# Kernel tuning notes

Hardware: AMD Instinct MI355X
Metric: run time of the kernel (lower is better)

Reference implementation:

```python
import jax, jax.numpy as jnp
from jax import lax
import numpy as np

D_MODEL = 1024
BATCH = 4
SEQ = 8192
DEPTH = 2

N_A = DEPTH // 2
N_B = DEPTH - N_A
MEM_LEN = 256
MEM_HEADS = 4
MEM_DH = D_MODEL // (2 * MEM_HEADS)
MEM_WIDTH = MEM_HEADS * MEM_DH
GLA_HEADS = 4
GLA_DV = D_MODEL // (2 * GLA_HEADS)
GLA_DK = GLA_DV // 2
GLA_QK = GLA_HEADS * GLA_DK
GLA_V = GLA_HEADS * GLA_DV
GLA_RANK = 16
GLA_TAU = 16.0
GLA_CHUNK = 64
NSA_HEADS = 8
NSA_GROUPS = 2
NSA_HPG = NSA_HEADS // NSA_GROUPS
NSA_DH = D_MODEL // (2 * NSA_HEADS)
NSA_WIDTH = NSA_HEADS * NSA_DH
KV_WIDTH = NSA_GROUPS * NSA_DH
CMP_BLOCK = 32
CMP_STRIDE = 16
CMP_HIDDEN = 256
SEL_BLOCK = 64
SEL_TOPN = 16
WINDOW = 512
Q_BLOCK = 128
FFN_DIM = ((8 * D_MODEL // 3 + 127) // 128) * 128
CONV_WIDTH = 3
EPS = 1e-6
A_PROJ = 2 * GLA_QK + 2 * GLA_V + GLA_RANK + MEM_WIDTH
B_PROJ = NSA_WIDTH + 3 * NSA_HEADS + MEM_WIDTH
SHARED_KV_PROJ = 6 * KV_WIDTH


F32 = jnp.float32


def rmsnorm(x, g):
    xf = x.astype(F32)
    y = xf * lax.rsqrt(jnp.mean(xf * xf, axis=-1, keepdims=True) + EPS)
    return y.astype(x.dtype) * g


def split_cols(z, widths):
    idx = [int(i) for i in np.cumsum(widths)[:-1]]
    return jnp.split(z, idx, axis=-1)


def masked_softmax(s, mask):
    s = jnp.where(mask, s.astype(F32), -jnp.inf)
    m = jnp.max(s, axis=-1, keepdims=True)
    m = jnp.where(jnp.isfinite(m), m, 0.0)
    e = jnp.exp(s - m)
    return e / jnp.maximum(jnp.sum(e, axis=-1, keepdims=True), 1e-30)


def alibi_slopes(n):
    return jnp.exp2(-8.0 * jnp.arange(1, n + 1, dtype=F32) / n)


def mem_attend(mq, mem_k, mem_v):
    B, T, _ = mq.shape
    qh = mq.reshape(B, T, MEM_HEADS, MEM_DH) * (MEM_DH ** -0.5)
    s = jnp.einsum('bthd,bmhd->bhtm', qh, mem_k)
    p = jax.nn.softmax(s.astype(F32), axis=-1).astype(mem_v.dtype)
    return jnp.einsum('bhtm,bmhd->bthd', p, mem_v).reshape(B, T, MEM_WIDTH)


def gla_chunked(q, k, v, log_a):
    B, T, H, DK = q.shape
    DV = v.shape[-1]
    C = GLA_CHUNK
    NC = T // C

    def chunks(a):
        return a.astype(F32).reshape(B, NC, C, H, a.shape[-1]).transpose(1, 0, 3, 2, 4)

    causal = jnp.tril(jnp.ones((C, C), dtype=bool))[:, :, None]

    def step(S, inp):
        qc, kc, vc, gc = inp
        b = jnp.cumsum(gc, axis=2)
        b_last = b[:, :, -1:, :]
        o_inter = jnp.einsum('bhtd,bhde->bhte', qc * jnp.exp(b), S)
        decay = jnp.exp(jnp.where(causal, b[:, :, :, None, :] - b[:, :, None, :, :], -jnp.inf))
        attn = jnp.einsum('bhtd,bhsd,bhtsd->bhts', qc, kc, decay)
        o = o_inter + jnp.einsum('bhts,bhse->bhte', attn, vc)
        S = jnp.exp(b_last[:, :, 0, :])[..., None] * S + jnp.einsum('bhsd,bhse->bhde', kc * jnp.exp(b_last - b), vc)
        return S, o

    S0 = jnp.zeros((B, H, DK, DV), F32)
    _, o = lax.scan(step, S0, (chunks(q), chunks(k), chunks(v), chunks(log_a)))
    return o.transpose(1, 0, 3, 2, 4).reshape(B, T, H, DV)


def gla_layer_mix(h, mem_k, mem_v, w_in, w_alpha, b_alpha, g_head, w_out):
    B, T, _ = h.shape
    q, k, v, r, alr, mq = split_cols(h @ w_in, [GLA_QK, GLA_QK, GLA_V, GLA_V, GLA_RANK, MEM_WIDTH])
    q = q.reshape(B, T, GLA_HEADS, GLA_DK) * (GLA_DK ** -0.5)
    k = k.reshape(B, T, GLA_HEADS, GLA_DK)
    v = v.reshape(B, T, GLA_HEADS, GLA_DV)
    log_a = jax.nn.log_sigmoid((alr @ w_alpha + b_alpha).astype(F32)) / GLA_TAU
    log_a = log_a.reshape(B, T, GLA_HEADS, GLA_DK)
    o = gla_chunked(q, k, v, log_a).astype(h.dtype)
    o = rmsnorm(o, g_head).reshape(B, T, GLA_V) * jax.nn.silu(r)
    m = mem_attend(mq, mem_k, mem_v)
    return jnp.concatenate([o, m], axis=-1) @ w_out


def compress_blocks(a, pe, w1, w2):
    B, T, G, DH = a.shape
    n_sub = CMP_BLOCK // CMP_STRIDE
    sub = a.reshape(B, T // CMP_STRIDE, CMP_STRIDE, G, DH)
    ncmp = T // CMP_STRIDE - n_sub + 1
    blocks = jnp.concatenate([sub[:, i:i + ncmp] for i in range(n_sub)], axis=2)
    blocks = blocks + pe[:, None, :]
    flat = blocks.transpose(0, 1, 3, 2, 4).reshape(B, ncmp, G, CMP_BLOCK * DH)
    return jax.nn.gelu(flat @ w1) @ w2


def nsa_shared_kv(x, g_kv, w_kv, pe_k, pe_v, w_ck1, w_ck2, w_cv1, w_cv2):
    B, T, _ = x.shape
    kv = (rmsnorm(x, g_kv) @ w_kv).reshape(B, T, 6, NSA_GROUPS, NSA_DH)
    k_c, v_c, k_s, v_s, k_w, v_w = [kv[:, :, i] for i in range(6)]
    return (compress_blocks(k_c, pe_k, w_ck1, w_ck2), compress_blocks(v_c, pe_v, w_cv1, w_cv2),
            k_s, v_s, k_w, v_w)


def selection_overlap(ncmp, ns):
    cs = jnp.arange(ncmp) * CMP_STRIDE
    ss = jnp.arange(ns) * SEL_BLOCK
    ov = jnp.minimum(cs[:, None] + CMP_BLOCK, ss[None, :] + SEL_BLOCK) - jnp.maximum(cs[:, None], ss[None, :])
    return jnp.clip(ov, 0, None).astype(F32) / CMP_BLOCK


def nsa_attend(q, gates, k_cmp, v_cmp, k_slc, v_slc, k_win, v_win):
    B, T, H, DH = q.shape
    G, HPG = NSA_GROUPS, NSA_HPG
    nqb = T // Q_BLOCK
    ncmp = k_cmp.shape[1]
    ns = T // SEL_BLOCK
    n_sel = min(SEL_TOPN, ns)
    slope = alibi_slopes(H).reshape(G, HPG)[None, None, :, :, None]
    cmp_end = jnp.arange(ncmp) * CMP_STRIDE + CMP_BLOCK - 1
    overlap = selection_overlap(ncmp, ns)

    def to_blocks(a):
        return a.reshape(B, ns, SEL_BLOCK, G, DH).transpose(0, 3, 1, 2, 4)

    ks_b, vs_b = to_blocks(k_slc), to_blocks(v_slc)
    pad = ((0, 0), (WINDOW, 0), (0, 0), (0, 0))
    kw_pad, vw_pad = jnp.pad(k_win, pad), jnp.pad(v_win, pad)
    gather = jax.vmap(jax.vmap(lambda blocks, ix: blocks[ix]))
    sel_off = jnp.arange(SEL_BLOCK)
    win_off = jnp.arange(Q_BLOCK + WINDOW)
    blk = jnp.arange(ns)

    def one_block(inp):
        qi, gi, bi = inp
        t = bi * Q_BLOCK + jnp.arange(Q_BLOCK)
        dist_c = (t[:, None] - cmp_end[None, :])
        s = jnp.einsum('bqghd,bngd->bqghn', qi, k_cmp).astype(F32) - slope * dist_c.astype(F32)[None, :, None, None, :]
        p_c = masked_softmax(s, (dist_c >= 0)[None, :, None, None, :])
        o_c = jnp.einsum('bqghn,bngd->bqghd', p_c.astype(v_cmp.dtype), v_cmp)
        cur = t // SEL_BLOCK
        imp = jnp.einsum('bqghn,nj->bqgj', p_c, overlap)
        valid = (blk[None, :] <= cur[:, None])[None, :, None, :]
        forced = ((blk[None, :] == 0) | (blk[None, :] == cur[:, None]) | (blk[None, :] == cur[:, None] - 1))[None, :, None, :]
        imp = jnp.where(forced, jnp.inf, jnp.where(valid, imp, -jnp.inf))
        _, idx = lax.top_k(imp, n_sel)
        idx = idx.transpose(0, 2, 1, 3)
        kg = gather(ks_b, idx).reshape(B, G, Q_BLOCK, n_sel * SEL_BLOCK, DH)
        vg = gather(vs_b, idx).reshape(B, G, Q_BLOCK, n_sel * SEL_BLOCK, DH)
        pos = (idx[..., None] * SEL_BLOCK + sel_off).reshape(B, G, Q_BLOCK, n_sel * SEL_BLOCK)
        dist_s = (t[None, None, :, None] - pos).transpose(0, 2, 1, 3)[:, :, :, None, :]
        s = jnp.einsum('bqghd,bgqsd->bqghs', qi, kg).astype(F32) - slope * dist_s.astype(F32)
        p_s = masked_softmax(s, dist_s >= 0)
        o_s = jnp.einsum('bqghs,bgqsd->bqghd', p_s.astype(vg.dtype), vg)
        start = bi * Q_BLOCK
        kw = lax.dynamic_slice_in_dim(kw_pad, start, Q_BLOCK + WINDOW, axis=1)
        vw = lax.dynamic_slice_in_dim(vw_pad, start, Q_BLOCK + WINDOW, axis=1)
        kpos = start - WINDOW + win_off
        dist_w = t[:, None] - kpos[None, :]
        mask_w = ((dist_w >= 0) & (dist_w < WINDOW) & (kpos >= 0)[None, :])[None, :, None, None, :]
        s = jnp.einsum('bqghd,bkgd->bqghk', qi, kw).astype(F32) - slope * dist_w.astype(F32)[None, :, None, None, :]
        p_w = masked_softmax(s, mask_w)
        o_w = jnp.einsum('bqghk,bkgd->bqghd', p_w.astype(vw.dtype), vw)
        return gi[..., 0:1] * o_c + gi[..., 1:2] * o_s + gi[..., 2:3] * o_w

    qb = q.reshape(B, nqb, Q_BLOCK, G, HPG, DH).transpose(1, 0, 2, 3, 4, 5)
    gb = gates.reshape(B, nqb, Q_BLOCK, G, HPG, 3).transpose(1, 0, 2, 3, 4, 5).astype(q.dtype)
    out = lax.map(one_block, (qb, gb, jnp.arange(nqb)))
    return out.transpose(1, 0, 2, 3, 4, 5).reshape(B, T, H * DH)


def nsa_layer_mix(h, shared, mem_k, mem_v, w_in, w_out):
    B, T, _ = h.shape
    q, gl, mq = split_cols(h @ w_in, [NSA_WIDTH, 3 * NSA_HEADS, MEM_WIDTH])
    q = q.reshape(B, T, NSA_HEADS, NSA_DH) * (NSA_DH ** -0.5)
    gates = jax.nn.sigmoid(gl.reshape(B, T, NSA_HEADS, 3))
    o = nsa_attend(q, gates, *shared)
    m = mem_attend(mq, mem_k, mem_v)
    return jnp.concatenate([o, m], axis=-1) @ w_out


def conv_ffn(h, w_up, conv_w, conv_b, w_down):
    T = h.shape[1]
    a, b = jnp.split(h @ w_up, 2, axis=-1)
    a_pad = jnp.pad(a, ((0, 0), (CONV_WIDTH - 1, 0), (0, 0)))
    a = sum(a_pad[:, j:j + T] * conv_w[j] for j in range(CONV_WIDTH)) + conv_b
    return (jax.nn.silu(a) * b) @ w_down


def setup_inputs(seed: int = 0) -> dict:
    key = jax.random.key(seed)
    ks = jax.random.split(key, 26)

    def nrm(k, shape, scale):
        return jax.random.normal(k, shape, F32) * scale

    def gain(k, shape):
        return 1.0 + 0.02 * jax.random.normal(k, shape, F32)

    D = D_MODEL
    return {
        'x': nrm(ks[0], (BATCH, SEQ, D), 1.0),
        'mem': nrm(ks[1], (BATCH, MEM_LEN, D), 1.0),
        'g_mix': gain(ks[2], (DEPTH, D)),
        'g_ffn': gain(ks[3], (DEPTH, D)),
        'g_mem': gain(ks[4], (DEPTH, D)),
        'w_mem_kv': nrm(ks[5], (DEPTH, D, 2 * MEM_WIDTH), D ** -0.5),
        'w_up': nrm(ks[6], (DEPTH, D, 2 * FFN_DIM), D ** -0.5),
        'conv_w': nrm(ks[7], (DEPTH, CONV_WIDTH, FFN_DIM), CONV_WIDTH ** -0.5),
        'conv_b': nrm(ks[8], (DEPTH, FFN_DIM), 0.01),
        'w_down': nrm(ks[9], (DEPTH, FFN_DIM, D), FFN_DIM ** -0.5),
        'a_w_in': nrm(ks[10], (N_A, D, A_PROJ), D ** -0.5),
        'a_w_alpha': nrm(ks[11], (N_A, GLA_RANK, GLA_QK), GLA_RANK ** -0.5),
        'a_b_alpha': nrm(ks[12], (N_A, GLA_QK), 0.01),
        'a_g_head': gain(ks[13], (N_A, GLA_DV)),
        'a_w_out': nrm(ks[14], (N_A, GLA_V + MEM_WIDTH, D), (GLA_V + MEM_WIDTH) ** -0.5),
        'g_kv': gain(ks[15], (D,)),
# ... rest of the reference not shown
```

## Files before the change

kernel.hip:

```cpp
#include <hip/hip_runtime.h>
#include <cstdio>
#include <cstdint>
namespace pg8 {
#define PG8_LAS __attribute__((address_space(3)))
typedef unsigned short bf16_t;
typedef short bf16x8 __attribute__((ext_vector_type(8)));
typedef float f32x4 __attribute__((ext_vector_type(4)));
typedef unsigned u32x4 __attribute__((ext_vector_type(4)));
typedef unsigned u32x2 __attribute__((ext_vector_type(2)));
constexpr int BM = 256, BK = 64, HALF = 128, HTB = HALF * BK * 2  , STAGE_BYTES = 8 * HTB, NXCD = 8, WGM = 8;

__host__ __device__ __forceinline__ int lds_byte(int r, int c) { const int st = (r >> 4) * 2 + (c >> 5), rr = r & 15, cc = c & 31, ob = rr * 64 + cc * 2; return st * 1024 + (ob ^ (((ob >> 9) & 1) << 5)); }
__host__ __device__ __forceinline__ void stage_rc(int b, int& R, int& C) { const int st = b / 1024, sb = b % 1024, swz = sb ^ (((sb >> 9) & 1) << 5); R = (st >> 1) * 16 + swz / 64; C = (st & 1) * 32 + (swz % 64) / 2; }
__host__ __device__ __forceinline__ int perm32(int rho) { const int n = rho >> 4, i = rho & 15; return 8 * (i >> 2) + 4 * n + (i & 3); }

struct Unit { int pm, pn; };
struct Gemm { const bf16_t* A; const bf16_t* Bt; int M, N, K, lda; };

struct StaticOrder {
    int nM, nN, nwg, G, c;
    __host__ __device__ void init(int M, int N, int G_, int c_) { nM = M / BM; nN = N / BM; nwg = nM * nN; G = G_; c = c_; }
    __host__ __device__ bool next(int i, Unit& u) const {
        const long L = (long)i * G + c; if (L >= nwg) return false;
        int wgid = (int)L; { const int q = nwg / NXCD, r = nwg % NXCD, xcd = wgid % NXCD, off = wgid / NXCD; wgid = (xcd < r ? xcd * (q + 1) : r * (q + 1) + (xcd - r) * q) + off; }
// ... 25 lines not shown
    const int x16 = (lane ^ 16) * 4, x32 = (lane ^ 32) * 4;
#pragma unroll
    for (int i = 0; i < 8; ++i) tv[i] = __int_as_float(__builtin_amdgcn_ds_bpermute(x16, __float_as_int(sv[i])));
#pragma unroll
    for (int i = 0; i < 8; ++i) sv[i] += tv[i];
#pragma unroll
    for (int i = 0; i < 8; ++i) tv[i] = __int_as_float(__builtin_amdgcn_ds_bpermute(x32, __float_as_int(sv[i])));
#pragma unroll
    for (int i = 0; i < 8; ++i) rs[i >> 2][i & 3] = __builtin_amdgcn_rsqf((sv[i] + tv[i]) * (1.0f / 1024.0f) + RMS_EPS);
}
__device__ __forceinline__ u32x4 pack8(const f32x4 v0, const f32x4 v1) { u32x4 w; w.x = cvt_pk_bf16(v0[0], v0[1]); w.y = cvt_pk_bf16(v0[2], v0[3]); w.z = cvt_pk_bf16(v1[0], v1[1]); w.w = cvt_pk_bf16(v1[2], v1[3]); return w; }

struct EpiScaleBf16 {
    static constexpr bool PERM = true, AFTER_DRAIN = false;
    bf16_t* O; int ldc; const float* SS; int sc_from, sc_to; float sc;
    __device__ __forceinline__ void operator()(f32x4 (&acc)[2][2][4][2], const Unit& u, int wr, int wc, int fr, int fq) const {
        asm volatile("" : "+v"(fr), "+v"(fq));
        const unsigned lrow = wr * 64 + fr; const unsigned lo = lrow * (unsigned)ldc * 2u + (unsigned)(wc * 32 + 8 * fq) * 2u, ls = lrow * 64u + (unsigned)fq * 16u;
        float rs[2][4]; rstd8(rs, (const char*)SS + (size_t)(u.pm * BM) * 64, ls, fr + 16 * fq);
        const float xs = (u.pn >= sc_from && u.pn < sc_to) ? sc : 1.0f;
#pragma unroll
        for (int ai = 0; ai < 2; ++ai)
#pragma unroll
            for (int m = 0; m < 4; ++m) { const int urow = u.pm * BM + ai * HALF + m * 16; char* ob = (char*)O + ((size_t)urow * ldc + u.pn * BM) * 2; const float r_ = rs[ai][m] * xs;
#pragma unroll
                for (int bj = 0; bj < 2; ++bj) *(u32x4*)(ob + lo + bj * HALF * 2) = pack8(acc[ai][bj][m][0] * r_, acc[ai][bj][m][1] * r_); }
    }
};

struct EpiResid {
    static constexpr bool PERM = true, AFTER_DRAIN = false;
    bf16_t* xb; float* SS;
    __device__ __forceinline__ void operator()(f32x4 (&acc)[2][2][4][2], const Unit& u, int wr, int wc, int fr, int fq) const {
        asm volatile("" : "+v"(fr), "+v"(fq));
        const unsigned lrow = wr * 64 + fr; const unsigned lo = lrow * 2048u + (unsigned)(wc * 32 + 8 * fq) * 2u, ls = lrow * 64u + (unsigned)wc * 4u;
        char* const xb0 = (char*)xb + (size_t)(u.pm * BM) * 2048 + (size_t)u.pn * 512;
        u32x4 rw[2][4][2];
#pragma unroll
        for (int ai = 0; ai < 2; ++ai)
#pragma unroll
            for (int m = 0; m < 4; ++m)
// ... 140 lines not shown
    bf16_t* kvc; bf16_t* PB; const float* SS;
    __device__ __forceinline__ void operator()(f32x4 (&acc)[2][2][4][2], const Unit& u, int wr, int wc, int fr, int fq) const {
        asm volatile("" : "+v"(fr), "+v"(fq));
        constexpr size_t KVSTRIDE = (size_t)8 * 8192 * 64;
        const unsigned lrow = wr * 64 + fr, ls = lrow * 64u + (unsigned)fq * 16u;
        const unsigned lkv = lrow * 128u + (unsigned)((wc & 1) * 32 + 8 * fq) * 2u, lpb = lrow * 2560u + (unsigned)(wc * 32 + 8 * fq) * 2u;
        const int g = wc >> 1, b = u.pm >> 5;
        float rsa[2][4]; rstd8(rsa, (const char*)SS + (size_t)(u.pm * BM) * 64, ls, fr + 16 * fq);
        const float xs = (u.pn == 3 || u.pn == 4) ? 0.125f * 1.4426950408889634f : ((u.pn == 5 || u.pn == 6) ? 0.08838834764831845f * 1.4426950408889634f : 1.0f);
#pragma unroll
        for (int ai = 0; ai < 2; ++ai)
#pragma unroll
            for (int m = 0; m < 4; ++m) { const int urow = u.pm * BM + ai * HALF + m * 16; const float rs = rsa[ai][m] * xs;
#pragma unroll
                for (int bj = 0; bj < 2; ++bj) { const u32x4 w = pack8(acc[ai][bj][m][0] * rs, acc[ai][bj][m][1] * rs);
                    if (u.pn < 3) *(u32x4*)((char*)kvc + ((size_t)(u.pn * 2 + bj) * KVSTRIDE + ((size_t)urow + (size_t)(b + g) * 8192) * 64) * 2 + lkv) = w;
                    else *(u32x4*)((char*)PB + ((size_t)urow * 1280 + (size_t)(u.pn - 3) * 256 + bj * HALF) * 2 + lpb) = w; } }
    }
};

struct EpiGelu {
    static constexpr bool PERM = true, AFTER_DRAIN = false;
    bf16_t* O; const float* bias;
    __device__ __forceinline__ static float gelu_t(float x) { const float u2 = 1.5957691216f * (x + 0.044715f * x * x * x); return x * sigmoid_f(u2); }
    __device__ __forceinline__ void operator()(f32x4 (&acc)[2][2][4][2], const Unit& u, int wr, int wc, int fr, int fq) const {
        asm volatile("" : "+v"(fr), "+v"(fq));
        const unsigned lrow = wr * 64 + fr, lc = (unsigned)(wc * 32 + 8 * fq), lo = lrow * 512u + lc * 2u;
        f32x4 bv[2][2];
#pragma unroll
        for (int bj = 0; bj < 2; ++bj) { bv[bj][0] = *(const f32x4*)((const char*)bias + lc * 4u + bj * 512); bv[bj][1] = *(const f32x4*)((const char*)bias + lc * 4u + bj * 512 + 16); }
// ... 357 lines not shown
    TrD d1 = tr_decode(F, (it + nw < hi) ? it + nw : it); float v1[32]; f32x4 g1a, g1b; tr_load(v1, g1a, g1b, d1, lane);
#pragma unroll 1
    for (;;) {
        const int it2 = it + 2 * nw;
        const TrD d2 = tr_decode(F, (it2 < hi) ? it2 : it); float v2[32]; f32x4 g2a, g2b; tr_load(v2, g2a, g2b, d2, lane);
        tr_store(v0, g0a, g0b, d0, scr, lane);
        if (it + nw >= hi) break;
        it += nw; d0 = d1; g0a = g1a; g0b = g1b; d1 = d2; g1a = g2a; g1b = g2b;
#pragma unroll
        for (int i = 0; i < 32; ++i) { v0[i] = v1[i]; v1[i] = v2[i]; }
    }
}
__device__ __forceinline__ void p0_prologue(Frame& F) {
    LAS float* scr = (LAS float*)(F.lds + F.wave * 16384);
    const int gw = blockIdx.x * NWAVES + F.wave, NGW = F.G * NWAVES, lane = F.lane;
    for (int m = gw; m < MROWS; m += NGW) row_to_bf16_ss(in_ptr(I_MEM) + (size_t)m * D, WSP(bf16, WS_MEMB) + (size_t)m * D, WSP(float, WS_SSM) + (size_t)m * 16, lane);
    for (int o = gw; o < 512; o += NGW) { const int task = o >> 2, mlp = task >> 6, gi = task & 63, j = (o & 3) * 64 + lane; const float* pe = in_ptr(mlp ? I_PEV : I_PEK) + 32 * gi; const float* w1 = in_ptr(mlp ? I_WCV1 : I_WCK1) + (size_t)(32 * gi) * 256 + j;
        float wv[32];
#pragma unroll
        for (int kk = 0; kk < 32; ++kk) wv[kk] = w1[kk * 256];
        float s_ = 0.f;
#pragma unroll
        for (int kk = 0; kk < 32; ++kk) s_ += pe[kk] * wv[kk];
        WSP(float, WS_BPART)[(size_t)task * 256 + j] = s_; }
    tr_items(F, scr, gw, NGW, 0, (F.G == 256) ? TR_NP0 : TR_NITEMS, lane);
    { const int gt = blockIdx.x * 512 + F.tid, NT = F.G * 512; const v4u z = {0u, 0u, 0u, 0u};
      for (int i = gt; i < 240 * 128; i += NT) *(GAS v4u*)(WSP(bf16, WS_WA) + (size_t)2064 * 1024 + (size_t)i * 8) = z;
      for (int i = gt; i < 232 * 128; i += NT) *(GAS v4u*)(WSP(bf16, WS_WB) + (size_t)1816 * 1024 + (size_t)i * 8) = z; }
    { const float* xin = in_ptr(I_X); bf16* xbp = WSP(bf16, WS_XB); float* ssp = WSP(float, WS_SS);
      f32x4 v[8][4];
#pragma unroll
      for (int q = 0; q < 8; ++q) { const int mq = gw + q * NGW;
// ... 108 lines not shown
        const int bh = v >> 5, b = bh >> 2, h = bh & 3, q0 = (v & 31) * 256 + wave * 32;
        const size_t row = (size_t)b * T + q0 + r32;
        bf16x8 qr[8];
#pragma unroll
        for (int d0 = 0; d0 < 8; ++d0) qr[d0] = *(const bf16x8*)(Qb + row * ldq + qcol0 + h * 128 + d0 * 16 + hi * 8);
        if (bh != cur_bh) {
            __syncthreads();
            const char* kg = (const char*)(MKV + (size_t)(b * 256) * 2048 + layer * 1024 + h * 128); const char* vg = kg + 1024;
#pragma unroll
            for (int j = 0; j < 8; ++j) { const int pc = wave * 8 + j;
                dma16(kg + (size_t)((pc >> 4) * 64 + lane) * 4096 + (pc & 15) * 16, Kl + (pc >> 4) * 16384 + (pc & 15) * 1024);
                dma16(vg + (size_t)((pc >> 4) * 64 + (pc & 3) * 16 + (lane >> 2)) * 4096 + ((pc >> 2) & 3) * 64 + (lane & 3) * 16, Vl + (pc >> 4) * 16384 + ((pc >> 2) & 3) * 4096 + (pc & 3) * 1024); }
            cur_bh = bh;
            asm volatile("s_waitcnt vmcnt(0)" ::: "memory");
            __syncthreads();
        }
        f32x16 o[4]; o[0] = (f32x16){}; o[1] = (f32x16){}; o[2] = (f32x16){}; o[3] = (f32x16){};
        float m = -INFINITY, l = 0.f;
#pragma unroll 1
        for (int kt = 0; kt < 4; ++kt) {
            f32x16 p0 = (f32x16){}, p1 = (f32x16){}; qkt<8>(p0, p1, Kl + kt * 16384, qr, r32, hi);
            s16x4 vl[2][4], vh[2][4]; vfrag_issue<2>(vl, vh, Vl + kt * 16384, lane);
            softmax_step<4>(p0, p1, m, l, o);
            bf16x8 pa[4]; pack_p(pa, p0, p1);
            pv_frag<2>(o, vl, vh, pa);
            s16x4 vl2[2][4], vh2[2][4]; vfrag_issue<2>(vl2, vh2, Vl + kt * 16384 + 8192, lane);
            pv_frag<2>(o + 2, vl2, vh2, pa);
        }
        l += __shfl_xor(l, 32); const float inv = 1.0f / l;
        bf16* op = CAT + row * 1024 + 512 + h * 128;
// ... 120 lines not shown
        }
        sp = (sp + ((nt + 1) >> 1)) & 1;
        __syncthreads();
#pragma unroll
        for (int db = 0; db < 2; ++db)
#pragma unroll
            for (int r = 0; r < 16; ++r) o[db][r] *= gate[0];
        {
            int q = tid >> 3, s8 = tid & 7; asm volatile("" : "+v"(q), "+v"(s8));
            unsigned mw0 = 0u, mw1 = 0u, mw2 = 0u, mw3 = 0u;
            if (cur < 16) { mw0 = (1u << (cur + 1)) - 1u; }
            else {
                float val[16];
#pragma unroll
                for (int k = 0; k < 16; ++k) { const int j = s8 + 8 * k;
                    val[k] = (j > cur) ? -INFINITY : ((j == 0 || j >= cur - 1) ? INFINITY : Lmain[q * NS_PITCH + j] + Lspill[q * NS_PITCH + j - 1]); }
#pragma unroll 1
                for (int round = 0; round < 16; ++round) {
                    float bv = val[0]; int bj = s8;
#pragma unroll
                    for (int k = 1; k < 16; ++k) { const bool gt = val[k] > bv; bv = gt ? val[k] : bv; bj = gt ? (s8 + 8 * k) : bj; }
#pragma unroll
                    for (int stp = 0; stp < 3; ++stp) {
                        const float ov = __int_as_float(stp == 0 ? __builtin_amdgcn_mov_dpp(__float_as_int(bv), 0xB1, 0xf, 0xf, true) : stp == 1 ? __builtin_amdgcn_mov_dpp(__float_as_int(bv), 0x4E, 0xf, 0xf, true) : __builtin_amdgcn_mov_dpp(__float_as_int(bv), 0x141, 0xf, 0xf, true));
                        const int oj = stp == 0 ? __builtin_amdgcn_mov_dpp(bj, 0xB1, 0xf, 0xf, true) : stp == 1 ? __builtin_amdgcn_mov_dpp(bj, 0x4E, 0xf, 0xf, true) : __builtin_amdgcn_mov_dpp(bj, 0x141, 0xf, 0xf, true);
                        const bool tk = (ov > bv) || (ov == bv && oj < bj); bv = tk ? ov : bv; bj = tk ? oj : bj; }
#pragma unroll
                    for (int k = 0; k < 16; ++k) val[k] = (bj == s8 + 8 * k) ? -INFINITY : val[k];
                    const unsigned bit = 1u << (bj & 31); const int wsel = bj >> 5;
                    mw0 |= (wsel == 0) ? bit : 0u; mw1 |= (wsel == 1) ? bit : 0u; mw2 |= (wsel == 2) ? bit : 0u; mw3 |= (wsel == 3) ? bit : 0u;
                }
            }
            if (s8 == 0) { Lmask[q * 4 + 0] = mw0; Lmask[q * 4 + 1] = mw1; Lmask[q * 4 + 2] = mw2; Lmask[q * 4 + 3] = mw3;
// ... 163 lines not shown
        for (int k = 0; k < NB_; ++k) { ds[k] = *(const unsigned*)(dsp + (size_t)k * 8192); dc[k] = *(const f32x2_*)(dcp + k * 64); }
#pragma unroll 1
        for (int c0 = 0; c0 < 128; c0 += NB_) { unsigned dn[NB_]; f32x2_ cn[NB_]; const int cn0 = c0 + NB_ < 128 ? c0 + NB_ : c0;
#pragma unroll
            for (int k = 0; k < NB_; ++k) { dn[k] = *(const unsigned*)(dsp + (size_t)(cn0 + k) * 8192); cn[k] = *(const f32x2_*)(dcp + (cn0 + k) * 64); }
#pragma unroll
            for (int k = 0; k < NB_; ++k) { *(unsigned*)(spp + (size_t)(c0 + k) * 8192) = pg8::cvt_pk_bf16(S0, S1); S0 = dc[k].x * S0 + bflo(ds[k]); S1 = dc[k].y * S1 + bfhi(ds[k]); }
#pragma unroll
            for (int k = 0; k < NB_; ++k) { ds[k] = dn[k]; dc[k] = cn[k]; } } }
}
__device__ __forceinline__ void ph_gla_out(Frame& F) {
    const bf16* __restrict__ PA = WSP(bf16, WS_R1); const bf16* __restrict__ SP = WSP(bf16, WS_SP); bf16* __restrict__ CAT = WSP(bf16, WS_CAT); const float* __restrict__ gh = in_ptr(I_AGHEAD);
    const int lane = F.lane, wave = F.wave, r32 = lane & 31, hi = lane >> 5;
    LAS unsigned char* lds = F.lds;
    typedef unsigned u32x4_t __attribute__((ext_vector_type(4)));
#pragma unroll 1
    for (int u = blockIdx.x; u < 512; u += F.G) {
        const int b = u >> 7, c = u & 127, row0 = b * T + c * 64, h = wave >> 1, tb = wave & 1, t = 32 * tb + r32;
        gla_dma_v(PA, row0, lds, wave, lane);
        bf16x8 qr[4], kf0[4];
#pragma unroll
        for (int ks = 0; ks < 4; ++ks) { qr[ks] = *(const bf16x8*)(PA + (size_t)(row0 + t) * NPA + PA_Q + h * 64 + 16 * ks + 8 * hi); kf0[ks] = *(const bf16x8*)(PA + (size_t)(row0 + r32) * NPA + PA_K + h * 64 + 16 * ks + 8 * hi); }
        f32x16 pT[2]; pT[0] = (f32x16){}; pT[1] = (f32x16){};
        if (tb == 1) { bf16x8 kf1[4];
#pragma unroll
            for (int ks = 0; ks < 4; ++ks) kf1[ks] = *(const bf16x8*)(PA + (size_t)(row0 + 32 + r32) * NPA + PA_K + h * 64 + 16 * ks + 8 * hi);
#pragma unroll
            for (int ks = 0; ks < 4; ++ks) pT[0] = __builtin_amdgcn_mfma_f32_32x32x16_bf16(kf0[ks], qr[ks], pT[0], 0, 0, 0);
#pragma unroll
            for (int ks = 0; ks < 4; ++ks) pT[1] = __builtin_amdgcn_mfma_f32_32x32x16_bf16(kf1[ks], qr[ks], pT[1], 0, 0, 0);
// ... 10 lines not shown
        { bf16x8 sf[4][4];
#pragma unroll
          for (int eb = 0; eb < 4; ++eb)
#pragma unroll
            for (int ks = 0; ks < 4; ++ks) sf[eb][ks] = *(const bf16x8*)(spb + (size_t)eb * 32 * 64 + 16 * ks);
#pragma unroll
          for (int eb = 0; eb < 4; ++eb) { o[eb] = (f32x16){};
#pragma unroll
            for (int ks = 0; ks < 4; ++ks) o[eb] = __builtin_amdgcn_mfma_f32_32x32x16_bf16(sf[eb][ks], qr[ks], o[eb], 0, 0, 0); } }
        const bf16* rp = PA + (size_t)(row0 + t) * NPA + PA_R + h * 128;
        v4u rw4[4][2];
#pragma unroll
        for (int eb = 0; eb < 4; ++eb)
#pragma unroll
            for (int rp2 = 0; rp2 < 2; ++rp2) rw4[eb][rp2] = *(const v4u*)(rp + 32 * eb + 16 * rp2 + 8 * hi);
        asm volatile("s_waitcnt vmcnt(0)" ::: "memory"); __syncthreads();
        { s16x4 vl[2][4], vh[2][4]; vfrag_issue<2>(vl, vh, lds + GL_V + h * 16384, lane); pv_frag<2>(o, vl, vh, pa);
          s16x4 vl2[2][4], vh2[2][4]; vfrag_issue<2>(vl2, vh2, lds + GL_V + h * 16384 + 8192, lane); pv_frag<2>(o + 2, vl2, vh2, pa); }
        float ss = 0.f;
#pragma unroll
        for (int eb = 0; eb < 4; ++eb)
#pragma unroll
            for (int r = 0; r < 16; ++r) ss += o[eb][r] * o[eb][r];
        ss += __shfl_xor(ss, 32);
        const float rs = __builtin_amdgcn_rsqf(ss * (1.0f / 128.0f) + 1e-6f);
        bf16* op = CAT + (size_t)(row0 + t) * 1024 + h * 128;
        v2u rw[4][4];
#pragma unroll
        for (int eb = 0; eb < 4; ++eb)
#pragma unroll
            for (int rp2 = 0; rp2 < 2; ++rp2) { const v4u w4 = rw4[eb][rp2];
                const auto r0 = __builtin_amdgcn_permlane32_swap(w4.x, w4.z, false, false); const auto r1 = __builtin_amdgcn_permlane32_swap(w4.y, w4.w, false, false);
                rw[eb][2 * rp2].x = r0[0]; rw[eb][2 * rp2].y = r1[0]; rw[eb][2 * rp2 + 1].x = r0[1]; rw[eb][2 * rp2 + 1].y = r1[1]; }
        f32x4 gv[4][4];
#pragma unroll
        for (int eb = 0; eb < 4; ++eb)
#pragma unroll
            for (int rg = 0; rg < 4; ++rg) gv[eb][rg] = *(const f32x4*)(gh + 32 * eb + 8 * rg + 4 * hi);
#pragma unroll
        for (int eb = 0; eb < 4; ++eb)
#pragma unroll
            for (int rg = 0; rg < 4; rg += 2) { v2u wp[2];
#pragma unroll
                for (int k = 0; k < 2; ++k) { const v2u w_ = rw[eb][rg + k]; const f32x4 g_ = gv[eb][rg + k]; const int r_ = 4 * (rg + k);
                    const float r0 = bflo(w_.x), r1 = bfhi(w_.x), r2 = bflo(w_.y), r3 = bfhi(w_.y);
                    const float y0 = o[eb][r_] * rs * g_.x * (r0 * pg8::sigmoid_f(r0)), y1 = o[eb][r_ + 1] * rs * g_.y * (r1 * pg8::sigmoid_f(r1)), y2 = o[eb][r_ + 2] * rs * g_.z * (r2 * pg8::sigmoid_f(r2)), y3 = o[eb][r_ + 3] * rs * g_.w * (r3 * pg8::sigmoid_f(r3));
                    wp[k].x = cvtpk(y0, y1); wp[k].y = cvtpk(y2, y3); }
                st_pair16(op + 32 * eb + 8 * rg, hi, wp[0], wp[1]); }
        __syncthreads();
    }
}
__device__ __forceinline__ void ph_ffn_fix(Frame& F, int layer) {
    typedef float f32x2_ __attribute__((ext_vector_type(2)));
    const float* __restrict__ bndA = WSP(float, WS_BND); const float* __restrict__ bndHA = WSP(float, WS_BND + BND_ONE); const float* __restrict__ bndHB = WSP(float, WS_BND + 2 * BND_ONE); bf16* __restrict__ H = WSP(bf16, WS_R1);
    const float* __restrict__ cw = in_ptr(I_CONVW) + (size_t)layer * 3 * FF; const float* __restrict__ cb = in_ptr(I_CONVB) + (size_t)layer * FF;
    const int gt = blockIdx.x * 512 + F.tid, NT = F.G * 512; constexpr int FP = FF / 2, NE = 512 * 2 * FP;
#pragma unroll 1
    for (int i0 = gt; i0 < NE; i0 += 4 * NT) {
        f32x2_ a0[4], pm1[4], pm2[4], h0[4], hb[4], w0[4], w1[4], w2[4], c0[4]; int fr_[4], G_[4], f_[4]; bool ok[4], first[4];
#pragma unroll
        for (int j = 0; j < 4; ++j) { const int idx = i0 + j * NT; ok[j] = idx < NE; const int id = ok[j] ? idx : 0; const int f = 2 * (id % FP), gr = id / FP, G = gr >> 1, fr = gr & 1; f_[j] = f; G_[j] = G; fr_[j] = fr; first[j] = (G & 127) == 0;
            const int Gp = first[j] ? G : G - 1; const size_t e = (size_t)gr * FF + f;
            a0[j] = *(const f32x2_*)(bndHA + e); hb[j] = *(const f32x2_*)(bndHB + e); pm1[j] = *(const f32x2_*)(bndA + ((size_t)Gp * 2 + 1) * FF + f); pm2[j] = *(const f32x2_*)(bndA + ((size_t)Gp * 2 + 0) * FF + f); h0[j] = *(const f32x2_*)(bndHA + ((size_t)G * 2) * FF + f);
            w0[j] = *(const f32x2_*)(cw + f); w1[j] = *(const f32x2_*)(cw + FF + f); w2[j] = *(const f32x2_*)(cw + 2 * FF + f); c0[j] = *(const f32x2_*)(cb + f); }
#pragma unroll
        for (int j = 0; j < 4; ++j) { if (!ok[j]) continue; float hv[2];
#pragma unroll
            for (int e = 0; e < 2; ++e) { const float p1 = first[j] ? 0.f : pm1[j][e], p2 = first[j] ? 0.f : pm2[j][e];
                const float a1 = fr_[j] ? h0[j][e] : p1, a2 = fr_[j] ? p1 : p2;
                const float cv = w0[j][e] * a2 + w1[j][e] * a1 + w2[j][e] * a0[j][e] + c0[j][e];
                hv[e] = cv / (1.0f + __expf(-cv)) * hb[j][e]; }
            *(unsigned*)(H + (size_t)(G_[j] * 64 + fr_[j]) * FF + f_[j]) = pk2(hv[0], hv[1]); }
    }
}
__device__ __forceinline__ void ph_cmp2(Frame& F) {
    const bf16* CH = WSP(bf16, WS_CH); bf16* KC = WSP(bf16, WS_KCMP); const bf16* W2 = WSP(bf16, WS_WC2);
    const int gw = blockIdx.x * NWAVES + F.wave, NGW = F.G * NWAVES, lane = F.lane, r32 = lane & 31, hi = lane >> 5;
#pragma unroll 1
    for (int u = gw; u < 512; u += NGW) { const int cb = u & 1, rb = (u >> 1) & 127, mlp = u >> 8;
        const bf16* ap = W2 + (size_t)(mlp * 64 + 32 * cb + r32) * 256 + 8 * hi; const bf16* bp = CH + ((size_t)mlp * 4096 + 32 * rb + r32) * 256 + 8 * hi;
        f32x16 acc = (f32x16){};
#pragma unroll
        for (int ks = 0; ks < 16; ++ks) acc = __builtin_amdgcn_mfma_f32_32x32x16_bf16(*(const bf16x8*)(ap + 16 * ks), *(const bf16x8*)(bp + 16 * ks), acc, 0, 0, 0);
        bf16* op = KC + ((size_t)mlp * 4096 + 32 * rb + r32) * 64 + 32 * cb;
#pragma unroll
        for (int rg = 0; rg < 4; rg += 2) { v2u w, w2; w.x = cvtpk(acc[4 * rg], acc[4 * rg + 1]); w.y = cvtpk(acc[4 * rg + 2], acc[4 * rg + 3]); w2.x = cvtpk(acc[4 * rg + 4], acc[4 * rg + 5]); w2.y = cvtpk(acc[4 * rg + 6], acc[4 * rg + 7]);
            st_pair16(op + 8 * rg, hi, w, w2); } }
}
__device__ __forceinline__ void ph_final(Frame& F, float* dst) {
    const float* __restrict__ SS = WSP(float, WS_SS); const float* gf = in_ptr(I_GFINAL);
    const int gw = blockIdx.x * NWAVES + F.wave, NGW = F.G * NWAVES, lane = F.lane;
    const bf16* __restrict__ XBp = WSP(bf16, WS_XB);
    f32x4 g[4];
#pragma unroll
    for (int j = 0; j < 4; ++j) g[j] = *((const f32x4*)gf + lane + 64 * j);
#pragma unroll 1
    for (int m0 = gw; m0 < M; m0 += 4 * NGW) {
        v2u xw[4][4]; f32x4 sv[4];
#pragma unroll
        for (int q = 0; q < 4; ++q) { const int m = (m0 + q * NGW) < M ? (m0 + q * NGW) : (M - 1); sv[q] = *(const f32x4*)(SS + (size_t)m * 16 + 4 * (lane & 3));
#pragma unroll
            for (int j = 0; j < 4; ++j) xw[q][j] = *((const GAS v2u*)(XBp + (size_t)m * D) + lane + 64 * j); }
// ... 30 lines not shown
    if (!MK_PHASE_LAUNCHES) bar = xcd_barrier_post((unsigned*)(F.ctl + CW_BAR), F.MISC + 8);
    using pg8::Gemm; using pg8::StaticOrder;
    const int bx = (int)blockIdx.x;
#pragma unroll 1
    for (int p = args.ph_lo; p < args.ph_hi; ++p) {
        { int t_ = threadIdx.x; asm volatile("" : "+v"(t_)); F.tid = t_; F.lane = t_ & 63; F.wave = __builtin_amdgcn_readfirstlane(t_ >> 6); }
        { GAS unsigned char* w_ = (GAS unsigned char*)args.ws; int g_ = gridDim.x; asm volatile("" : "+s"(w_), "+s"(g_)); F.ws = (unsigned char*)w_; F.G = g_; }
        bf16* const XB = WSP(bf16, WS_XB); bf16* const CAT = WSP(bf16, WS_CAT); float* const SS = WSP(float, WS_SS); bf16* const R1 = WSP(bf16, WS_R1);
        switch (p) {
        case 0: if (PH_ON(0)) p0_prologue(F); break;
        case 1:
#pragma unroll 1
            for (int s = 0; s < 2 * PH_ON(1); ++s) {
                Gemm g = s ? Gemm{WSP(bf16, WS_MEMB), WSP(bf16, WS_WM), MROWS, 2048, D, D} : Gemm{XB, WSP(bf16, WS_WA), M, NPA, D, D};
                StaticOrder S; S.init(g.M, g.N, F.G, s ? (bx + 128) % F.G : bx);
                pg8::EpiScaleBf16 E = s ? pg8::EpiScaleBf16{WSP(bf16, WS_MKV), 2048, WSP(float, WS_SSM), 0, 0, 1.0f} : pg8::EpiScaleBf16{R1, NPA, SS, PA_MQ / 256, PA_MQ / 256 + 2, MEM_QSCALE};
                pg8::gemm_phase<pg8::EpiScaleBf16, StaticOrder, true, true>(F.lds, g, S, E);
            }
            if (PH_ON(1) && F.G == 256 && bx >= 160) tr_items(F, (LAS float*)(F.lds + F.wave * 16384), (bx - 160) * NWAVES + F.wave, 96 * NWAVES, TR_NP0, TR_NITEMS, F.lane);
            if (PH_ON(1) && bx == F.G - 1) bias1_reduce(F);
            break;
        case 2: if (PH_ON(2)) { ph_gla_local(F); ph_memattn_mfma(F, R1, NPA, PA_MQ, 0, bx, F.G); } break;
        case 3: if (PH_ON(3)) ph_gla_scan(F); break;
        case 4: if (PH_ON(4)) ph_gla_out(F); break;
        case 5: case 8: case 13: case 16: if (PH_ON(5)) {
            const bool ffn = (p == 8 || p == 16); const int layer = p > 8 ? 1 : 0;
            Gemm g = ffn ? Gemm{R1, WSP(bf16, WS_WD) + (size_t)layer * D * FF, M, D, FF, FF} : Gemm{CAT, WSP(bf16, layer ? WS_WOB : WS_WOA), M, D, D, D};
            StaticOrder S; S.init(M, D, F.G, bx);
            if (p == 16 && F.G == 256) {
                pg8::EpiFinal E{XB, SS, F.out, in_ptr(I_GFINAL), (unsigned*)(F.ctl + CW_PANEL)};
                pg8::gemm_phase<pg8::EpiFinal, StaticOrder, true, true>(F.lds, g, S, E);
// ... 7 lines not shown
            pg8::EpiUp E{R1, SS, in_ptr(I_CONVW) + (size_t)layer * 3 * FF, in_ptr(I_CONVB) + (size_t)layer * FF, WSP(float, WS_BND), WSP(float, WS_BND + BND_ONE), WSP(float, WS_BND + 2 * BND_ONE)};
            pg8::gemm_phase<pg8::EpiUp, StaticOrder, true, true>(F.lds, g, S, E);
            break; }
        case 7: case 15: if (PH_ON(7)) ph_ffn_fix(F, p == 15 ? 1 : 0); break;
        case 9: if (PH_ON(9)) {
            Gemm g{XB, WSP(bf16, WS_WB), M, NG5, D, D}; StaticOrder S; S.init(M, NG5, F.G, bx); pg8::EpiProjB E{WSP(bf16, WS_KVC), R1, SS};
            pg8::gemm_phase<pg8::EpiProjB, StaticOrder, true, true>(F.lds, g, S, E);
            break; }
        case 10:
#pragma unroll 1
            for (int s = 0; s < 2 * PH_ON(10); ++s) {
                Gemm g{WSP(bf16, WS_KVC) + (size_t)s * KVSTRIDE, WSP(bf16, WS_WC1) + (size_t)s * 256 * 2048, 4096, 256, 2048, 1024};
                StaticOrder S; S.init(4096, 256, F.G, s ? (bx + 240) % F.G : bx);
                pg8::EpiGelu E{WSP(bf16, WS_CH) + (size_t)s * 4096 * 256, WSP(float, WS_BIAS1) + s * 256};
                pg8::gemm_phase<pg8::EpiGelu, StaticOrder, true, true>(F.lds, g, S, E);
            }
            __syncthreads();
            if (PH_ON(10)) { if (F.G > 64) { if (bx >= 32) ph_memattn_mfma(F, R1, NPB, PB_MQ, 1, bx - 32, F.G - 32); }
                             else ph_memattn_mfma(F, R1, NPB, PB_MQ, 1, bx, F.G); }
            break;
        case 11: if (PH_ON(11)) ph_cmp2(F); break;
        case 12: if (PH_ON(12)) ph_nsa_mfma(F); break;
        case 17: if (PH_ON(17) && F.G != 256) ph_final(F, F.out); break;
        default: break;
        }
        if (p + 1 < args.ph_hi && !(p == 16 && F.G == 256)) xcd_barrier(bar);
    }
}

extern "C" void kernel_launch(void* const* d_in, const int* in_sizes, int n_in, void* d_out, int out_size, void* d_ws, size_t ws_size, hipStream_t stream) {
    static int grid = 0;
    if (grid == 0) {
        if (n_in != 26 || in_sizes[0] != M * D || out_size != M * D || ws_size < WS_END) { fprintf(stderr, "kernel_launch: unexpected shapes (n_in %d, in0 %d, out %d, ws %zu); nothing launched\n", n_in, n_in > 0 ? in_sizes[0] : -1, out_size, ws_size); grid = -1; return; }
        int dev = 0, cus = 0, per_cu = 0;
        if (hipGetDevice(&dev) != hipSuccess || hipDeviceGetAttribute(&cus, hipDeviceAttributeMultiprocessorCount, dev) != hipSuccess) { grid = -1; return; }
        if (hipFuncSetAttribute((const void*)yoco_fwd, hipFuncAttributeMaxDynamicSharedMemorySize, LDS_BYTES) != hipSuccess) { fprintf(stderr, "kernel_launch: hipFuncSetAttribute failed\n"); grid = -1; return; }
        if (hipOccupancyMaxActiveBlocksPerMultiprocessor(&per_cu, (const void*)yoco_fwd, NWAVES * 64, LDS_BYTES) != hipSuccess || per_cu < 1) { fprintf(stderr, "kernel_launch: occupancy query reports %d blocks per CU\n", per_cu); (void)hipGetLastError(); grid = -1; return; }
        grid = cus;
        if (grid > 256) grid = 256;
    }
    if (grid < 0) return;
// ... 14 lines not shown
```

Baseline: 2.079 ms.

## Fuse compressed-KV second MLP into GELU phase and tune several phases

Folds the second compression MLP (cmp2) into the GELU GEMM phase: each block computes its own row blocks right after its epilogue, so a separate phase and one grid barrier go away. Also skips stores of padded epilogue columns, hoists a gate load ahead of a barrier, and widens the FFN-fix loop from 4 to 8 items per iteration. It further adds s_sleep and s_setprio tweaks, staggers the prologue work assignment, and replaces the top-k forced-selection INF entries with precomputed mask bits, cutting the selection rounds from 16 to 13. The fusion relies on the same block both writing and reading CH after only a local sync, and several of these are timing-sensitive heuristics.

```diff
diff --git a/kernel.hip b/kernel.hip
--- a/kernel.hip
+++ b/kernel.hip
@@ -63,17 +63,19 @@
 struct EpiScaleBf16 {
     static constexpr bool PERM = true, AFTER_DRAIN = false;
     bf16_t* O; int ldc; const float* SS; int sc_from, sc_to; float sc;
+    int pad_pn, pad_cols;
     __device__ __forceinline__ void operator()(f32x4 (&acc)[2][2][4][2], const Unit& u, int wr, int wc, int fr, int fq) const {
         asm volatile("" : "+v"(fr), "+v"(fq));
         const unsigned lrow = wr * 64 + fr; const unsigned lo = lrow * (unsigned)ldc * 2u + (unsigned)(wc * 32 + 8 * fq) * 2u, ls = lrow * 64u + (unsigned)fq * 16u;
         float rs[2][4]; rstd8(rs, (const char*)SS + (size_t)(u.pm * BM) * 64, ls, fr + 16 * fq);
         const float xs = (u.pn >= sc_from && u.pn < sc_to) ? sc : 1.0f;
+        const int ncol = (u.pn == pad_pn) ? pad_cols : BM;
 #pragma unroll
         for (int ai = 0; ai < 2; ++ai)
 #pragma unroll
             for (int m = 0; m < 4; ++m) { const int urow = u.pm * BM + ai * HALF + m * 16; char* ob = (char*)O + ((size_t)urow * ldc + u.pn * BM) * 2; const float r_ = rs[ai][m] * xs;
 #pragma unroll
-                for (int bj = 0; bj < 2; ++bj) *(u32x4*)(ob + lo + bj * HALF * 2) = pack8(acc[ai][bj][m][0] * r_, acc[ai][bj][m][1] * r_); }
+                for (int bj = 0; bj < 2; ++bj) if (bj * HALF + wc * 32 + 8 * fq < ncol) *(u32x4*)(ob + lo + bj * HALF * 2) = pack8(acc[ai][bj][m][0] * r_, acc[ai][bj][m][1] * r_); }
     }
 };
 
@@ -244,6 +246,7 @@
             for (int m = 0; m < 4; ++m) { const int urow = u.pm * BM + ai * HALF + m * 16; const float rs = rsa[ai][m] * xs;
 #pragma unroll
                 for (int bj = 0; bj < 2; ++bj) { const u32x4 w = pack8(acc[ai][bj][m][0] * rs, acc[ai][bj][m][1] * rs);
+                    if (u.pn == 7 && bj * HALF + wc * 32 + 8 * fq >= 24) continue;
                     if (u.pn < 3) *(u32x4*)((char*)kvc + ((size_t)(u.pn * 2 + bj) * KVSTRIDE + ((size_t)urow + (size_t)(b + g) * 8192) * 64) * 2 + lkv) = w;
                     else *(u32x4*)((char*)PB + ((size_t)urow * 1280 + (size_t)(u.pn - 3) * 256 + bj * HALF) * 2 + lpb) = w; } }
     }
@@ -631,8 +634,8 @@
 __device__ __forceinline__ void p0_prologue(Frame& F) {
     LAS float* scr = (LAS float*)(F.lds + F.wave * 16384);
     const int gw = blockIdx.x * NWAVES + F.wave, NGW = F.G * NWAVES, lane = F.lane;
-    for (int m = gw; m < MROWS; m += NGW) row_to_bf16_ss(in_ptr(I_MEM) + (size_t)m * D, WSP(bf16, WS_MEMB) + (size_t)m * D, WSP(float, WS_SSM) + (size_t)m * 16, lane);
-    for (int o = gw; o < 512; o += NGW) { const int task = o >> 2, mlp = task >> 6, gi = task & 63, j = (o & 3) * 64 + lane; const float* pe = in_ptr(mlp ? I_PEV : I_PEK) + 32 * gi; const float* w1 = in_ptr(mlp ? I_WCV1 : I_WCK1) + (size_t)(32 * gi) * 256 + j;
+    for (int m = (gw + NGW / 2) % NGW; m < MROWS; m += NGW) row_to_bf16_ss(in_ptr(I_MEM) + (size_t)m * D, WSP(bf16, WS_MEMB) + (size_t)m * D, WSP(float, WS_SSM) + (size_t)m * 16, lane);
+    for (int o = (gw + NGW - NGW / 4) % NGW; o < 512; o += NGW) { const int task = o >> 2, mlp = task >> 6, gi = task & 63, j = (o & 3) * 64 + lane; const float* pe = in_ptr(mlp ? I_PEV : I_PEK) + 32 * gi; const float* w1 = in_ptr(mlp ? I_WCV1 : I_WCK1) + (size_t)(32 * gi) * 256 + j;
         float wv[32];
 #pragma unroll
         for (int kk = 0; kk < 32; ++kk) wv[kk] = w1[kk * 256];
@@ -771,6 +774,7 @@
             cur_bh = bh;
             asm volatile("s_waitcnt vmcnt(0)" ::: "memory");
             __syncthreads();
+            if (wave >= 4) __builtin_amdgcn_s_sleep(56);
         }
         f32x16 o[4]; o[0] = (f32x16){}; o[1] = (f32x16){}; o[2] = (f32x16){}; o[3] = (f32x16){};
         float m = -INFINITY, l = 0.f;
@@ -921,9 +925,11 @@
                 float val[16];
 #pragma unroll
                 for (int k = 0; k < 16; ++k) { const int j = s8 + 8 * k;
-                    val[k] = (j > cur) ? -INFINITY : ((j == 0 || j >= cur - 1) ? INFINITY : Lmain[q * NS_PITCH + j] + Lspill[q * NS_PITCH + j - 1]); }
-#pragma unroll 1
-                for (int round = 0; round < 16; ++round) {
+                    val[k] = (j > cur || j == 0 || j >= cur - 1) ? -INFINITY : Lmain[q * NS_PITCH + j] + Lspill[q * NS_PITCH + j - 1]; }
+                { const int f1 = cur - 1; mw0 = 1u; const unsigned b1 = 1u << (f1 & 31), b2 = 1u << (cur & 31); const int w1 = f1 >> 5, w2 = cur >> 5;
+                  mw0 |= (w1 == 0 ? b1 : 0u) | (w2 == 0 ? b2 : 0u); mw1 |= (w1 == 1 ? b1 : 0u) | (w2 == 1 ? b2 : 0u); mw2 |= (w1 == 2 ? b1 : 0u) | (w2 == 2 ? b2 : 0u); mw3 |= (w1 == 3 ? b1 : 0u) | (w2 == 3 ? b2 : 0u); }
+#pragma unroll 1
+                for (int round = 0; round < 13; ++round) {
                     float bv = val[0]; int bj = s8;
 #pragma unroll
                     for (int k = 1; k < 16; ++k) { const bool gt = val[k] > bv; bv = gt ? val[k] : bv; bj = gt ? (s8 + 8 * k) : bj; }
@@ -1117,6 +1123,7 @@
     const int lane = F.lane, wave = F.wave, r32 = lane & 31, hi = lane >> 5;
     LAS unsigned char* lds = F.lds;
     typedef unsigned u32x4_t __attribute__((ext_vector_type(4)));
+    if (wave >= 4) __builtin_amdgcn_s_setprio(1);
 #pragma unroll 1
     for (int u = blockIdx.x; u < 512; u += F.G) {
         const int b = u >> 7, c = u & 127, row0 = b * T + c * 64, h = wave >> 1, tb = wave & 1, t = 32 * tb + r32;
@@ -1157,6 +1164,11 @@
         for (int eb = 0; eb < 4; ++eb)
 #pragma unroll
             for (int rp2 = 0; rp2 < 2; ++rp2) rw4[eb][rp2] = *(const v4u*)(rp + 32 * eb + 16 * rp2 + 8 * hi);
+        f32x4 gv[4][4];
+#pragma unroll
+        for (int eb = 0; eb < 4; ++eb)
+#pragma unroll
+            for (int rg = 0; rg < 4; ++rg) gv[eb][rg] = *(const f32x4*)(gh + 32 * eb + 8 * rg + 4 * hi);
         asm volatile("s_waitcnt vmcnt(0)" ::: "memory"); __syncthreads();
         { s16x4 vl[2][4], vh[2][4]; vfrag_issue<2>(vl, vh, lds + GL_V + h * 16384, lane); pv_frag<2>(o, vl, vh, pa);
           s16x4 vl2[2][4], vh2[2][4]; vfrag_issue<2>(vl2, vh2, lds + GL_V + h * 16384 + 8192, lane); pv_frag<2>(o + 2, vl2, vh2, pa); }
@@ -1175,11 +1187,6 @@
             for (int rp2 = 0; rp2 < 2; ++rp2) { const v4u w4 = rw4[eb][rp2];
                 const auto r0 = __builtin_amdgcn_permlane32_swap(w4.x, w4.z, false, false); const auto r1 = __builtin_amdgcn_permlane32_swap(w4.y, w4.w, false, false);
                 rw[eb][2 * rp2].x = r0[0]; rw[eb][2 * rp2].y = r1[0]; rw[eb][2 * rp2 + 1].x = r0[1]; rw[eb][2 * rp2 + 1].y = r1[1]; }
-        f32x4 gv[4][4];
-#pragma unroll
-        for (int eb = 0; eb < 4; ++eb)
-#pragma unroll
-            for (int rg = 0; rg < 4; ++rg) gv[eb][rg] = *(const f32x4*)(gh + 32 * eb + 8 * rg + 4 * hi);
 #pragma unroll
         for (int eb = 0; eb < 4; ++eb)
 #pragma unroll
@@ -1192,6 +1199,7 @@
                 st_pair16(op + 32 * eb + 8 * rg, hi, wp[0], wp[1]); }
         __syncthreads();
     }
+    __builtin_amdgcn_s_setprio(0);
 }
 __device__ __forceinline__ void ph_ffn_fix(Frame& F, int layer) {
     typedef float f32x2_ __attribute__((ext_vector_type(2)));
@@ -1199,15 +1207,15 @@
     const float* __restrict__ cw = in_ptr(I_CONVW) + (size_t)layer * 3 * FF; const float* __restrict__ cb = in_ptr(I_CONVB) + (size_t)layer * FF;
     const int gt = blockIdx.x * 512 + F.tid, NT = F.G * 512; constexpr int FP = FF / 2, NE = 512 * 2 * FP;
 #pragma unroll 1
-    for (int i0 = gt; i0 < NE; i0 += 4 * NT) {
-        f32x2_ a0[4], pm1[4], pm2[4], h0[4], hb[4], w0[4], w1[4], w2[4], c0[4]; int fr_[4], G_[4], f_[4]; bool ok[4], first[4];
-#pragma unroll
-        for (int j = 0; j < 4; ++j) { const int idx = i0 + j * NT; ok[j] = idx < NE; const int id = ok[j] ? idx : 0; const int f = 2 * (id % FP), gr = id / FP, G = gr >> 1, fr = gr & 1; f_[j] = f; G_[j] = G; fr_[j] = fr; first[j] = (G & 127) == 0;
+    for (int i0 = gt; i0 < NE; i0 += 8 * NT) {
+        f32x2_ a0[8], pm1[8], pm2[8], h0[8], hb[8], w0[8], w1[8], w2[8], c0[8]; int fr_[8], G_[8], f_[8]; bool ok[8], first[8];
+#pragma unroll
+        for (int j = 0; j < 8; ++j) { const int idx = i0 + j * NT; ok[j] = idx < NE; const int id = ok[j] ? idx : 0; const int f = 2 * (id % FP), gr = id / FP, G = gr >> 1, fr = gr & 1; f_[j] = f; G_[j] = G; fr_[j] = fr; first[j] = (G & 127) == 0;
             const int Gp = first[j] ? G : G - 1; const size_t e = (size_t)gr * FF + f;
             a0[j] = *(const f32x2_*)(bndHA + e); hb[j] = *(const f32x2_*)(bndHB + e); pm1[j] = *(const f32x2_*)(bndA + ((size_t)Gp * 2 + 1) * FF + f); pm2[j] = *(const f32x2_*)(bndA + ((size_t)Gp * 2 + 0) * FF + f); h0[j] = *(const f32x2_*)(bndHA + ((size_t)G * 2) * FF + f);
             w0[j] = *(const f32x2_*)(cw + f); w1[j] = *(const f32x2_*)(cw + FF + f); w2[j] = *(const f32x2_*)(cw + 2 * FF + f); c0[j] = *(const f32x2_*)(cb + f); }
 #pragma unroll
-        for (int j = 0; j < 4; ++j) { if (!ok[j]) continue; float hv[2];
+        for (int j = 0; j < 8; ++j) { if (!ok[j]) continue; float hv[2];
 #pragma unroll
             for (int e = 0; e < 2; ++e) { const float p1 = first[j] ? 0.f : pm1[j][e], p2 = first[j] ? 0.f : pm2[j][e];
                 const float a1 = fr_[j] ? h0[j][e] : p1, a2 = fr_[j] ? p1 : p2;
@@ -1216,11 +1224,11 @@
             *(unsigned*)(H + (size_t)(G_[j] * 64 + fr_[j]) * FF + f_[j]) = pk2(hv[0], hv[1]); }
     }
 }
-__device__ __forceinline__ void ph_cmp2(Frame& F) {
+__device__ __forceinline__ void ph_cmp2(Frame& F, int mlp, int rb_lo, int n_rb, int gw, int NGW) {
     const bf16* CH = WSP(bf16, WS_CH); bf16* KC = WSP(bf16, WS_KCMP); const bf16* W2 = WSP(bf16, WS_WC2);
-    const int gw = blockIdx.x * NWAVES + F.wave, NGW = F.G * NWAVES, lane = F.lane, r32 = lane & 31, hi = lane >> 5;
-#pragma unroll 1
-    for (int u = gw; u < 512; u += NGW) { const int cb = u & 1, rb = (u >> 1) & 127, mlp = u >> 8;
+    const int lane = F.lane, r32 = lane & 31, hi = lane >> 5;
+#pragma unroll 1
+    for (int u = gw; u < 2 * n_rb; u += NGW) { const int cb = u & 1, rb = rb_lo + (u >> 1);
         const bf16* ap = W2 + (size_t)(mlp * 64 + 32 * cb + r32) * 256 + 8 * hi; const bf16* bp = CH + ((size_t)mlp * 4096 + 32 * rb + r32) * 256 + 8 * hi;
         f32x16 acc = (f32x16){};
 #pragma unroll
@@ -1229,6 +1237,23 @@
 #pragma unroll
         for (int rg = 0; rg < 4; rg += 2) { v2u w, w2; w.x = cvtpk(acc[4 * rg], acc[4 * rg + 1]); w.y = cvtpk(acc[4 * rg + 2], acc[4 * rg + 3]); w2.x = cvtpk(acc[4 * rg + 4], acc[4 * rg + 5]); w2.y = cvtpk(acc[4 * rg + 6], acc[4 * rg + 7]);
             st_pair16(op + 8 * rg, hi, w, w2); } }
+}
+__device__ __forceinline__ void cmp2_rowblock(Frame& F, int mlp, int rb) {
+    const bf16* CH = WSP(bf16, WS_CH); bf16* KC = WSP(bf16, WS_KCMP); const bf16* W2 = WSP(bf16, WS_WC2);
+    const int lane = F.lane, r32 = lane & 31, hi = lane >> 5;
+    const bf16* bp = CH + ((size_t)mlp * 4096 + 32 * rb + r32) * 256 + 8 * hi; const bf16* ap = W2 + (size_t)(mlp * 64 + r32) * 256 + 8 * hi;
+    bf16x8 bq[16], a0[16], a1[16];
+#pragma unroll
+    for (int ks = 0; ks < 16; ++ks) { bq[ks] = *(const bf16x8*)(bp + 16 * ks); a0[ks] = *(const bf16x8*)(ap + 16 * ks); a1[ks] = *(const bf16x8*)(ap + 32 * 256 + 16 * ks); }
+    f32x16 acc0 = (f32x16){}, acc1 = (f32x16){};
+#pragma unroll
+    for (int ks = 0; ks < 16; ++ks) { acc0 = __builtin_amdgcn_mfma_f32_32x32x16_bf16(a0[ks], bq[ks], acc0, 0, 0, 0); acc1 = __builtin_amdgcn_mfma_f32_32x32x16_bf16(a1[ks], bq[ks], acc1, 0, 0, 0); }
+    bf16* op = KC + ((size_t)mlp * 4096 + 32 * rb + r32) * 64;
+#pragma unroll
+    for (int cb = 0; cb < 2; ++cb)
+#pragma unroll
+        for (int rg = 0; rg < 4; rg += 2) { const f32x16& acc = cb ? acc1 : acc0; v2u w, w2; w.x = cvtpk(acc[4 * rg], acc[4 * rg + 1]); w.y = cvtpk(acc[4 * rg + 2], acc[4 * rg + 3]); w2.x = cvtpk(acc[4 * rg + 4], acc[4 * rg + 5]); w2.y = cvtpk(acc[4 * rg + 6], acc[4 * rg + 7]);
+            st_pair16(op + 32 * cb + 8 * rg, hi, w, w2); }
 }
 __device__ __forceinline__ void ph_final(Frame& F, float* dst) {
     const float* __restrict__ SS = WSP(float, WS_SS); const float* gf = in_ptr(I_GFINAL);
@@ -1289,7 +1314,7 @@
             for (int s = 0; s < 2 * PH_ON(1); ++s) {
                 Gemm g = s ? Gemm{WSP(bf16, WS_MEMB), WSP(bf16, WS_WM), MROWS, 2048, D, D} : Gemm{XB, WSP(bf16, WS_WA), M, NPA, D, D};
                 StaticOrder S; S.init(g.M, g.N, F.G, s ? (bx + 128) % F.G : bx);
-                pg8::EpiScaleBf16 E = s ? pg8::EpiScaleBf16{WSP(bf16, WS_MKV), 2048, WSP(float, WS_SSM), 0, 0, 1.0f} : pg8::EpiScaleBf16{R1, NPA, SS, PA_MQ / 256, PA_MQ / 256 + 2, MEM_QSCALE};
+                pg8::EpiScaleBf16 E = s ? pg8::EpiScaleBf16{WSP(bf16, WS_MKV), 2048, WSP(float, WS_SSM), 0, 0, 1.0f, -1, 0} : pg8::EpiScaleBf16{R1, NPA, SS, PA_MQ / 256, PA_MQ / 256 + 2, MEM_QSCALE, PA_ALR / 256, 16};
                 pg8::gemm_phase<pg8::EpiScaleBf16, StaticOrder, true, true>(F.lds, g, S, E);
             }
             if (PH_ON(1) && F.G == 256 && bx >= 160) tr_items(F, (LAS float*)(F.lds + F.wave * 16384), (bx - 160) * NWAVES + F.wave, 96 * NWAVES, TR_NP0, TR_NITEMS, F.lane);
@@ -1327,17 +1352,20 @@
                 StaticOrder S; S.init(4096, 256, F.G, s ? (bx + 240) % F.G : bx);
                 pg8::EpiGelu E{WSP(bf16, WS_CH) + (size_t)s * 4096 * 256, WSP(float, WS_BIAS1) + s * 256};
                 pg8::gemm_phase<pg8::EpiGelu, StaticOrder, true, true>(F.lds, g, S, E);
+                asm volatile("s_waitcnt vmcnt(0)" ::: "memory"); __syncthreads();
+#pragma unroll 1
+                for (int i = 0; ; ++i) { pg8::Unit u; if (!S.next(i, u)) break; cmp2_rowblock(F, s, 8 * u.pm + F.wave); }
             }
             __syncthreads();
             if (PH_ON(10)) { if (F.G > 64) { if (bx >= 32) ph_memattn_mfma(F, R1, NPB, PB_MQ, 1, bx - 32, F.G - 32); }
                              else ph_memattn_mfma(F, R1, NPB, PB_MQ, 1, bx, F.G); }
             break;
-        case 11: if (PH_ON(11)) ph_cmp2(F); break;
+        case 11: break;
         case 12: if (PH_ON(12)) ph_nsa_mfma(F); break;
         case 17: if (PH_ON(17) && F.G != 256) ph_final(F, F.out); break;
         default: break;
         }
-        if (p + 1 < args.ph_hi && !(p == 16 && F.G == 256)) xcd_barrier(bar);
+        if (p + 1 < args.ph_hi && !(p == 16 && F.G == 256) && p != 11) xcd_barrier(bar);
     }
 }
 
```

Measured after the change: 2.069 ms (median of 2 runs). About the same (-0.5%).
